# Performance work log

Hardware: AMD Instinct MI355X
Metric: run time of the kernel (lower is better)

Reference implementation:

```python
import jax, jax.numpy as jnp
from jax import lax
import numpy as np

D_MODEL = 1024
BATCH = 8
SEQ = 8192
DEPTH = 2

CTX_LEN = 256
GRID_W = 64
HEAD_DIM = 64
ROPE_THETA = 10000.0
NORM_EPS = 1e-6
A_HEADS = 8
A_KV_HEADS = 2
B_HEADS = 8
B_KV_HEADS = 2
WINDOW = 128
BLOCK = 128
AB_Q_COLS = (A_HEADS + B_HEADS) * HEAD_DIM
AB_KV_COLS = 2 * (A_KV_HEADS + B_KV_HEADS) * HEAD_DIM
AB_IN = AB_Q_COLS + AB_KV_COLS
AB_OUT = (A_HEADS + B_HEADS) * HEAD_DIM
C_HEADS = 12
C_WIDTH = C_HEADS * HEAD_DIM
DECAY_LORA = 64
ICLR_LORA = 64
GATE_LORA = 128
LNX_EPS = 64e-5
C_SPLITS = (C_WIDTH, C_WIDTH, C_WIDTH, DECAY_LORA, DECAY_LORA, ICLR_LORA, ICLR_LORA, GATE_LORA)
C_IN = sum(C_SPLITS)
D_GROUPS = 4
D_GROUP_DIM = 64
D_WIDTH = D_GROUPS * D_GROUP_DIM
POOL_WINDOWS = (2, 4, 8, 16)
CD_IN = C_IN + D_WIDTH
CD_OUT = C_WIDTH + D_WIDTH
FFN_HIDDEN = -(-8 * D_MODEL // (3 * 256)) * 256


def rms_norm(x, gain, eps=NORM_EPS):
    xf = x.astype(jnp.float32)
    y = xf * lax.rsqrt(jnp.mean(xf * xf, axis=-1, keepdims=True) + eps)
    return (y * gain.astype(jnp.float32)).astype(x.dtype)


def modulate(h, shift, scale):
    return h * (1.0 + scale) + shift


def swiglu(h, w_in, w_out):
    gate, up = jnp.split(h @ w_in, 2, axis=-1)
    return (jax.nn.silu(gate) * up) @ w_out


def axial_rope_tables(n):
    rows = n // GRID_W
    row = jnp.repeat(jnp.arange(rows, dtype=jnp.float32), GRID_W)
    col = jnp.tile(jnp.arange(GRID_W, dtype=jnp.float32), rows)
    n_freq = HEAD_DIM // 4
    inv = ROPE_THETA ** (-jnp.arange(n_freq, dtype=jnp.float32) / n_freq)
    ang = jnp.concatenate([row[:, None] * inv[None, :], col[:, None] * inv[None, :]], axis=-1)
    return jnp.cos(ang), jnp.sin(ang)


def apply_rope(x, cos, sin):
    half = x.shape[-1] // 2
    xf = x.astype(jnp.float32)
    x1, x2 = xf[..., :half], xf[..., half:]
    c = cos[None, :, None, :]
    s = sin[None, :, None, :]
    return jnp.concatenate([x1 * c - x2 * s, x2 * c + x1 * s], axis=-1).astype(x.dtype)


def _heads(z, h):
    return z.reshape(z.shape[0], z.shape[1], h, HEAD_DIM)


def gqa_attend(q, k, v, mask=None, sink=None):
    b, m, hq, d = q.shape
    hkv = k.shape[2]
    g = hq // hkv
    qg = q.reshape(b, m, hkv, g, d)
    s = jnp.einsum("bmkgd,bskd->bkgms", qg, k, preferred_element_type=jnp.float32) * (d ** -0.5)
    if mask is not None:
        s = jnp.where(mask, s, -jnp.inf)
    if sink is not None:
        sk = jnp.broadcast_to(sink.astype(jnp.float32).reshape(1, hkv, g, 1, 1), s.shape[:-1] + (1,))
        s = jnp.concatenate([s, sk], axis=-1)
    p = jax.nn.softmax(s, axis=-1)
    if sink is not None:
        p = p[..., :-1]
    o = jnp.einsum("bkgms,bskd->bmkgd", p.astype(v.dtype), v)
    return o.reshape(b, m, hq * d)


def window_attention(q, k, v, kc, vc, sink):
    b, n, hq, d = q.shape
    n_ctx = kc.shape[1]
    span = BLOCK + 2 * WINDOW
    kp = jnp.pad(k, ((0, 0), (WINDOW, WINDOW), (0, 0), (0, 0)))
    vp = jnp.pad(v, ((0, 0), (WINDOW, WINDOW), (0, 0), (0, 0)))
    r_idx = jnp.arange(BLOCK)
    s_idx = jnp.arange(span)
    ctx_mask = jnp.ones((BLOCK, n_ctx), dtype=bool)

    def one_block(i):
        start = i * BLOCK
        qb = lax.dynamic_slice_in_dim(q, start, BLOCK, axis=1)
        kb = jnp.concatenate([lax.dynamic_slice_in_dim(kp, start, span, axis=1), kc], axis=1)
        vb = jnp.concatenate([lax.dynamic_slice_in_dim(vp, start, span, axis=1), vc], axis=1)
        qpos = start + r_idx
        kpos = start - WINDOW + s_idx
        local = (jnp.abs(qpos[:, None] - kpos[None, :]) <= WINDOW) & ((kpos >= 0) & (kpos < n))[None, :]
        mask = jnp.concatenate([local, ctx_mask], axis=1)
        return gqa_attend(qb, kb, vb, mask=mask, sink=sink)

    out = lax.map(one_block, jnp.arange(n // BLOCK))
    return jnp.moveaxis(out, 0, 1).reshape(b, n, hq * d)


def global_attention(q, k, v, kc, vc):
    b, n, hq, d = q.shape
    kk = jnp.concatenate([k, kc], axis=1)
    vv = jnp.concatenate([v, vc], axis=1)

    def one_block(i):
        qb = lax.dynamic_slice_in_dim(q, i * BLOCK, BLOCK, axis=1)
        return gqa_attend(qb, kk, vv)

    out = lax.map(one_block, jnp.arange(n // BLOCK))
    return jnp.moveaxis(out, 0, 1).reshape(b, n, hq * d)


def _split_q(p):
    aq, bq = jnp.split(p, [A_HEADS * HEAD_DIM], axis=-1)
    return _heads(aq, A_HEADS), _heads(bq, B_HEADS)


def _split_kv(p):
    a = A_KV_HEADS * HEAD_DIM
    bw = B_KV_HEADS * HEAD_DIM
    ak, av, bk, bv = jnp.split(p, [a, 2 * a, 2 * a + bw], axis=-1)
    return _heads(ak, A_KV_HEADS), _heads(av, A_KV_HEADS), _heads(bk, B_KV_HEADS), _heads(bv, B_KV_HEADS)


def mixer_ab(hl, hc, w_in, q_gain, k_gain, sink, w_out, cos, sin, ctx_out):
    pl = hl @ w_in
    aq, bq = _split_q(pl[..., :AB_Q_COLS])
    ak, av, bk, bv = _split_kv(pl[..., AB_Q_COLS:])
    aq = apply_rope(aq, cos, sin)
    ak = apply_rope(ak, cos, sin)
    bq = apply_rope(rms_norm(bq, q_gain), cos, sin)
    bk = apply_rope(rms_norm(bk, k_gain), cos, sin)
    pc = hc @ (w_in if ctx_out else w_in[:, AB_Q_COLS:])
    ak_c, av_c, bk_c, bv_c = _split_kv(pc[..., -AB_KV_COLS:])
    bk_c = rms_norm(bk_c, k_gain)
    ya = window_attention(aq, ak, av, ak_c, av_c, sink)
    yb = global_attention(bq, bk, bv, bk_c, bv_c)
    out_l = jnp.concatenate([ya, yb], axis=-1) @ w_out
    if not ctx_out:
        return out_l, None
    aq_c, bq_c = _split_q(pc[..., :AB_Q_COLS])
    ya_c = gqa_attend(aq_c, ak_c, av_c, sink=sink)
    yb_c = gqa_attend(rms_norm(bq_c, q_gain), bk_c, bv_c)
    out_c = jnp.concatenate([ya_c, yb_c], axis=-1) @ w_out
    return out_l, out_c


def token_shift_centred(u):
    up = jnp.pad(u, ((0, 0), (1, 1), (0, 0)))
    return 0.5 * (up[:, :-2] + up[:, 2:])


def rwkv_prepare(pc, mu, w0, w2, a0, a2, g2, k_k, k_a):
    b, t, _ = pc.shape
    pc = pc.astype(jnp.float32)
    pc = pc + (token_shift_centred(pc) - pc) * mu
    r, k, v, xw_f, xw_b, xa_f, xa_b, xg = jnp.split(pc, np.cumsum(C_SPLITS)[:-1], axis=-1)
    g = jax.nn.sigmoid(xg) @ g2
    kk = _heads(k * k_k, C_HEADS)
    kk = kk / jnp.maximum(jnp.sqrt(jnp.sum(kk * kk, axis=-1, keepdims=True)), 1e-12)
    dirs = []
    for d, (xw, xa) in enumerate(((xw_f, xa_f), (xw_b, xa_b))):
        w_log = -jax.nn.softplus(-(w0[d] + jnp.tanh(xw) @ w2[d])) - 0.5
        a = jax.nn.sigmoid(a0[d] + xa @ a2[d])
        k_d = k * (1.0 + (a - 1.0) * k_a)
        decay = jnp.exp(-jnp.exp(w_log))
        dirs.append((_heads(decay, C_HEADS), _heads(k_d, C_HEADS), kk * _heads(a, C_HEADS)))
    return _heads(r, C_HEADS), _heads(v, C_HEADS), kk, g, dirs


def rwkv7_scan(s0, decay, k, v, kk, bvec, r, reverse):
    xs = (decay, k, v, kk, bvec) + (() if r is None else (r,))
    xs = tuple(jnp.moveaxis(z, 1, 0) for z in xs)

    def step(S, inp):
        w_t, k_t, v_t, kk_t, b_t = inp[:5]
        sa = jnp.einsum("bhvk,bhk->bhv", S, -kk_t)
        S = S * w_t[:, :, None, :] + sa[..., None] * b_t[:, :, None, :] + v_t[..., None] * k_t[:, :, None, :]
        y = None if r is None else jnp.einsum("bhvk,bhk->bhv", S, inp[5])
        return S, y

    s_fin, ys = lax.scan(step, s0, xs, reverse=reverse)
    return s_fin, (None if r is None else jnp.moveaxis(ys, 0, 1))


def rwkv_bidirectional(prep, s0_f, s0_b, with_output):
    r, v, kk, g, dirs = prep
    outs = []
    finals = []
    for (decay, k_d, b_d), s0, rev in zip(dirs, (s0_f, s0_b), (False, True)):
        s_fin, y = rwkv7_scan(s0, decay, k_d, v, kk, b_d, r if with_output else None, rev)
        finals.append(s_fin)
        outs.append(y)
    y = outs[0] + outs[1] if with_output else None
    return y, finals[0], finals[1]


def rwkv_output(y, prep, lnx_w, lnx_b, r_k):
    r, v, kk, g, dirs = prep
    b, t = y.shape[:2]
    mean = jnp.mean(y, axis=-1, keepdims=True)
    var = jnp.mean(jnp.square(y - mean), axis=-1, keepdims=True)
    yn = ((y - mean) * lax.rsqrt(var + LNX_EPS)).reshape(b, t, C_WIDTH) * lnx_w + lnx_b
    bonus = sum(jnp.sum(r * k_d * r_k, axis=-1, keepdims=True) * v for (_, k_d, _) in dirs)
    return (yn + bonus.reshape(b, t, C_WIDTH)) * g


def multiscale_pool(u, pool_w, pool_scale):
    b, t, _ = u.shape
    uf = u.astype(jnp.float32).reshape(b, t, D_GROUPS, D_GROUP_DIM)
    cs = jnp.pad(jnp.cumsum(uf, axis=1), ((0, 0), (1, 0), (0, 0), (0, 0)))
    pos = jnp.arange(t)
    outs = []
    for gi, w in enumerate(POOL_WINDOWS):
        lo = jnp.clip(pos - w // 2, 0, t)
        hi = jnp.clip(pos + (w - 1 - w // 2) + 1, 0, t)
        csg = cs[:, :, gi]
        mean = (csg[:, hi] - csg[:, lo]) / (hi - lo).astype(jnp.float32)[None, :, None]
        outs.append(mean - uf[:, :, gi])
    pooled = jnp.stack(outs, axis=2)
    y = jnp.einsum("btgi,gio->btgo", pooled, pool_w.astype(jnp.float32)).reshape(b, t, D_WIDTH)
    return (y * pool_scale).astype(u.dtype)


def mixer_cd(hl, hc, w_in, mu, w0, w2, a0, a2, g2, k_k, k_a, r_k, lnx_w, lnx_b,
             pool_w, pool_scale, w_out, ctx_out):
    rw = (mu, w0, w2, a0, a2, g2, k_k, k_a)
    b = hl.shape[0]
    pl = hl @ w_in
    pc = hc @ (w_in if ctx_out else w_in[:, :C_IN])
    prep_c = rwkv_prepare(pc[..., :C_IN], *rw)
    zeros = jnp.zeros((b, C_HEADS, HEAD_DIM, HEAD_DIM), jnp.float32)
    yc, s_f, s_b = rwkv_bidirectional(prep_c, zeros, zeros, ctx_out)
    prep_l = rwkv_prepare(pl[..., :C_IN], *rw)
    yl, _, _ = rwkv_bidirectional(prep_l, s_f, s_b, True)
    out_l = jnp.concatenate([rwkv_output(yl, prep_l, lnx_w, lnx_b, r_k).astype(hl.dtype),
                             multiscale_pool(pl[..., C_IN:], pool_w, pool_scale)], axis=-1) @ w_out
    if not ctx_out:
        return out_l, None
    out_c = jnp.concatenate([rwkv_output(yc, prep_c, lnx_w, lnx_b, r_k).astype(hc.dtype),
                             multiscale_pool(pc[..., C_IN:], pool_w, pool_scale)], axis=-1) @ w_out
    return out_l, out_c


def setup_inputs(seed: int = 0) -> dict:
    key = jax.random.key(seed)
    keys = iter(jax.random.split(key, 32))
    f32 = jnp.float32
    n_even = (DEPTH + 1) // 2
# ... rest of the reference not shown
```

## Files before the change

kernel.hip:

```cpp
#include <hip/hip_runtime.h>
#include <hip/hip_cooperative_groups.h>
#include <cstdio>
#include <cstdint>
namespace cg = cooperative_groups;

typedef unsigned short bf16_t;
typedef short bf16x8 __attribute__((ext_vector_type(8)));
typedef float f32x4 __attribute__((ext_vector_type(4)));
typedef float f32x16 __attribute__((ext_vector_type(16)));
typedef float f32x2 __attribute__((ext_vector_type(2)));
typedef unsigned u32x4 __attribute__((ext_vector_type(4)));
typedef unsigned u32x2 __attribute__((ext_vector_type(2)));
#define DI __device__ __forceinline__

constexpr int NLAT = 65536, NCTX = 2048, NTOK = NLAT + NCTX, DM = 1024, SEQ = 8192, CTXL = 256;
constexpr int FFH = 2816, CDIN = 2944, KVLEN = SEQ + CTXL;
constexpr float EPS = 1e-6f, LNX_EPS = 64e-5f;
constexpr float QSCALE = 0.125f * 1.4426950408889634f, LOG2E = 1.4426950408889634f;

constexpr size_t MB = 1u << 20;
constexpr size_t OFF_WAB_IN = 0, OFF_WAB_OUT = 3 * MB, OFF_WCD_IN = 5 * MB, OFF_WCD_OUT = 11 * MB, OFF_WFFN_IN = 13 * MB, OFF_WFFN_OUT = 35 * MB,
                 OFF_WG2 = 46 * MB, OFF_MOD = 47 * MB, OFF_MODP = 48 * MB, OFF_ROPE = 52 * MB, OFF_XLC = 53 * MB, OFF_H = 61 * MB, OFF_BIG = 193 * MB;
constexpr size_t OFF_PL0 = OFF_BIG, OFF_KB = OFF_BIG + 198 * MB, OFF_VT = OFF_BIG + 231 * MB;
constexpr size_t OFF_HID = OFF_BIG;
// ... 87 lines not shown
        const bf16_t* Bu = Bt + (size_t)(tn * 256) * ldb;
        const unsigned voA = (unsigned)(lr * lda + lc * 8), voB = (unsigned)(lr * ldb + lc * 8);
        f32x16 acc[2][4];
#pragma unroll
        for (int i = 0; i < 2; ++i)
#pragma unroll
            for (int j = 0; j < 4; ++j)
#pragma unroll
                for (int r = 0; r < 16; ++r) acc[i][j][r] = 0.f;
        u32x4 ra[4], rb[8];
#pragma unroll
        for (int i = 0; i < 4; ++i) ra[i] = *(const u32x4*)((Au + (size_t)(32 * i) * lda) + voA);
#pragma unroll
        for (int i = 0; i < 8; ++i) rb[i] = *(const u32x4*)((Bu + (size_t)(32 * i) * ldb) + voB);
        for (int kt = 0; kt < nk; ++kt) {
#pragma unroll
            for (int i = 0; i < 4; ++i) *(u32x4*)(lds + swz(lr + 32 * i, lc)) = ra[i];
#pragma unroll
            for (int i = 0; i < 8; ++i) *(u32x4*)(lds + 16384 + swz(lr + 32 * i, lc)) = rb[i];
            __syncthreads();
            if (kt + 1 < nk) {
#pragma unroll
                for (int i = 0; i < 4; ++i) ra[i] = *(const u32x4*)((Au + (size_t)(32 * i) * lda + (kt + 1) * 64) + voA);
#pragma unroll
                for (int i = 0; i < 8; ++i) rb[i] = *(const u32x4*)((Bu + (size_t)(32 * i) * ldb + (kt + 1) * 64) + voB);
            }
            __builtin_amdgcn_s_setprio(1);
#pragma unroll 2
            for (int ks = 0; ks < 4; ++ks) {
                bf16x8 af[2], bfr[4];
                const unsigned xo = (c0 ^ (unsigned)(2 * ks)) << 4;
#pragma unroll
                for (int i = 0; i < 2; ++i) af[i] = *(const bf16x8*)(lds + (roA + xo) + i * 4096);
#pragma unroll
                for (int j = 0; j < 4; ++j) bfr[j] = *(const bf16x8*)(lds + (roB + xo) + j * 4096);
#pragma unroll
                for (int i = 0; i < 2; ++i)
#pragma unroll
                    for (int j = 0; j < 4; ++j) acc[i][j] = MFMA32(af[i], bfr[j], acc[i][j]);
            }
            __builtin_amdgcn_s_setprio(0);
            __syncthreads();
        }
        int lane_e = lane; asm volatile("" : "+v"(lane_e));
        epi.template operator()<4>(acc, tm * 128 + wm * 64, tn * 256 + wn * 128, lane_e);
    }
}

DI int cu(int r) { return (r & 3) + 8 * (r >> 2); }
struct EpiStoreBf16 {
    bf16_t* C; int ldc;
    template <int NI> DI void operator()(const f32x16 (&acc)[2][NI], int row0, int col0, int lane) const {
        if (col0 >= ldc) return;
        const unsigned lo = (unsigned)(4 * (lane >> 5) * ldc + (lane & 31));
        bf16_t* base = C + (size_t)row0 * ldc + col0;
#pragma unroll
        for (int mi = 0; mi < 2; ++mi)
#pragma unroll
            for (int ni = 0; ni < NI; ++ni)
#pragma unroll
                for (int r = 0; r < 16; ++r) (base + (size_t)(32 * mi + cu(r)) * ldc + 32 * ni)[lo] = f2bf(acc[mi][ni][r]);
    }
};
struct EpiResidual {
    const float* srcL; const float* srcC; float* dstL; float* dstC; const float* mod; int gate_idx;
    template <int NI> DI void operator()(const f32x16 (&acc)[2][NI], int row0, int col0, int lane) const {
        const bool lat = row0 < NLAT;
        const float* src = (lat ? srcL + (size_t)row0 * DM : srcC + (size_t)(row0 - NLAT) * DM) + col0;
        float* dst = (lat ? dstL + (size_t)row0 * DM : dstC + (size_t)(row0 - NLAT) * DM) + col0;
        const float* g = mod + ((lat ? (row0 >> 13) : 8) * 6 + gate_idx) * 1024 + col0;
        const unsigned l31 = lane & 31, lo = (unsigned)(4 * (lane >> 5) * DM) + l31;
#pragma unroll
        for (int ni = 0; ni < NI; ++ni) {
            const float gv = (g + 32 * ni)[l31];
            float sv[32];
#pragma unroll
            for (int q = 0; q < 32; ++q) sv[q] = (src + (32 * (q >> 4) + cu(q & 15)) * DM + 32 * ni)[lo];
#pragma unroll
            for (int q = 0; q < 32; ++q) (dst + (32 * (q >> 4) + cu(q & 15)) * DM + 32 * ni)[lo] = sv[q] + gv * acc[q >> 4][ni][q & 15];
            asm volatile("" ::: "memory");
        }
    }
};
struct EpiSwiglu {
    bf16_t* Hd;
    template <int NI> DI void operator()(const f32x16 (&acc)[2][NI], int row0, int col0, int lane) const {
        const unsigned lo = (unsigned)(4 * (lane >> 5) * FFH + (lane & 31));
        bf16_t* base = Hd + (size_t)row0 * FFH + (col0 >> 1);
#pragma unroll
        for (int pr = 0; pr < NI / 2; ++pr)
#pragma unroll
            for (int mi = 0; mi < 2; ++mi)
#pragma unroll
                for (int r = 0; r < 16; ++r) { const float g = acc[mi][2 * pr][r], u = acc[mi][2 * pr + 1][r]; (base + (32 * mi + cu(r)) * FFH + 32 * pr)[lo] = f2bf(g * sigmoidf_(g) * u); }
    }
};
struct EpiGateMul {
    bf16_t* Y;
    template <int NI> DI void operator()(const f32x16 (&acc)[2][NI], int row0, int col0, int lane) const {
        const unsigned lo = (unsigned)(4 * (lane >> 5) * DM + (lane & 31));
        bf16_t* base = Y + (size_t)row0 * DM + col0;
#pragma unroll
        for (int mi = 0; mi < 2; ++mi)
#pragma unroll
            for (int ni = 0; ni < NI; ++ni)
#pragma unroll
                for (int r = 0; r < 16; ++r) { bf16_t* p = base + (32 * mi + cu(r)) * DM + 32 * ni; p[lo] = f2bf(bf2f(p[lo]) * acc[mi][ni][r]); }
    }
};

DI void transpose_tile(const float* __restrict__ W, int ldw, int K, bf16_t* __restrict__ Wt, int k0, int n0, int ffn_map, float* t  ) {
    const int tid = otid();
    {
        const int n = tid & 63; int src = n0 + n;
        if (ffn_map) { const int np = n0 + n; const int j32 = np >> 6, s = (np >> 5) & 1, i = np & 31; src = s * FFH + j32 * 32 + i; }
#pragma unroll
        for (int i = 0; i < 16; ++i) { const int k = i * 4 + (tid >> 6); t[k * 65 + n] = W[(size_t)(k0 + k) * ldw + src]; }
    }
    __syncthreads();
#pragma unroll
    for (int i = 0; i < 2; ++i) {
        const int n = (tid >> 3) + 32 * i, kc = tid & 7;
        u32x4 v;
        v.x = pk2(t[(kc * 8 + 0) * 65 + n], t[(kc * 8 + 1) * 65 + n]); v.y = pk2(t[(kc * 8 + 2) * 65 + n], t[(kc * 8 + 3) * 65 + n]);
        v.z = pk2(t[(kc * 8 + 4) * 65 + n], t[(kc * 8 + 5) * 65 + n]); v.w = pk2(t[(kc * 8 + 6) * 65 + n], t[(kc * 8 + 7) * 65 + n]);
        *(u32x4*)(Wt + (size_t)(n0 + n) * K + k0 + kc * 8) = v;
    }
    __syncthreads();
}
DI void prep_phase(const Params& P, unsigned char* lds) {
    float* t = (float*)lds;
    unsigned char* ws = P.ws;
    for (int j = blockIdx.x; j < 5880; j += gridDim.x) {
        const float* W; int ldw, K, Nout, map = 0, jj = j; bf16_t* Wt;
        if (jj < 384) { W = P.ab_w_in; ldw = 1536; K = 1024; Nout = 1536; Wt = (bf16_t*)(ws + OFF_WAB_IN); }
        else if ((jj -= 384) < 256) { W = P.ab_w_out; ldw = 1024; K = 1024; Nout = 1024; Wt = (bf16_t*)(ws + OFF_WAB_OUT); }
        else if ((jj -= 256) < 736) { W = P.cd_w_in; ldw = CDIN; K = 1024; Nout = CDIN; Wt = (bf16_t*)(ws + OFF_WCD_IN); }
        else if ((jj -= 736) < 256) { W = P.cd_w_out; ldw = 1024; K = 1024; Nout = 1024; Wt = (bf16_t*)(ws + OFF_WCD_OUT); }
        else if ((jj -= 256) < 2816) { const int l = jj / 1408; jj -= l * 1408; W = P.ffn_w_in + (size_t)l * 1024 * 5632; ldw = 5632; K = 1024; Nout = 5632; map = 1; Wt = (bf16_t*)(ws + OFF_WFFN_IN + l * WFFN_IN_SZ); }
        else if ((jj -= 2816) < 1408) { const int l = jj / 704; jj -= l * 704; W = P.ffn_w_out + (size_t)l * FFH * 1024; ldw = 1024; K = FFH; Nout = 1024; Wt = (bf16_t*)(ws + OFF_WFFN_OUT + l * WFFN_OUT_SZ); }
        else { jj -= 1408; W = P.cd_g2; ldw = 768; K = 128; Nout = 768; Wt = (bf16_t*)(ws + OFF_WG2); }
        const int nNt = Nout / 64; const int kt = jj / nNt, nt = jj - kt * nNt;
        transpose_tile(W, ldw, K, Wt, kt * 64, nt * 64, map, t);
    }
    float* MODP = (float*)(ws + OFF_MODP);
    for (int j = blockIdx.x; j < 384; j += gridDim.x) {
        const int l = j / 192, r2 = j % 192, ks = r2 / 24, cb = r2 % 24;
        const int tid = otid();
        __syncthreads();
        for (int e = tid; e < 9 * 128; e += 256) { const int r = e >> 7, kk = e & 127; const float v = r < 8 ? P.c[r * 1024 + ks * 128 + kk] : P.c_ctx[ks * 128 + kk]; t[e] = v * sigmoidf_(v); }
        __syncthreads();
        const int col = cb * 256 + tid;
        const float* w = P.ada_w + ((size_t)l * 1024 + ks * 128) * 6144 + col;
        float a[9];
#pragma unroll
        for (int r = 0; r < 9; ++r) a[r] = 0.f;
#pragma unroll 4
        for (int kk = 0; kk < 128; ++kk) { const float wv = w[(size_t)kk * 6144];
#pragma unroll
            for (int r = 0; r < 9; ++r) a[r] += t[r * 128 + kk] * wv; }
#pragma unroll
        for (int r = 0; r < 9; ++r) MODP[((size_t)(ks * 2 + l) * 9 + r) * 6144 + col] = a[r];
    }
    if (blockIdx.x == 0) {
        float* ct = (float*)(ws + OFF_ROPE); float* st = ct + 2048;
        for (int e = otid(); e < 2048; e += 256) {
            const int pos = e >> 4, j = e & 15;
            const float inv = exp2f(-(float)j * (13.287712379549449f / 16.0f));
            const float ang = (float)pos * inv;
            double rev = (double)ang * 0.15915494309189535; rev -= floor(rev);
            const float rv = (float)rev;
            ct[e] = __builtin_amdgcn_cosf(rv); st[e] = __builtin_amdgcn_sinf(rv);
        }
    }
}
DI void modfinal_phase(const Params& P) {
    const float* MODP = (const float*)(P.ws + OFF_MODP); float* MOD = (float*)(P.ws + OFF_MOD);
    for (int e = blockIdx.x * 256 + otid(); e < 2 * 9 * 6144; e += gridDim.x * 256) {
        const int l = e / (9 * 6144), col = e % 6144;
        float s = P.ada_b[l * 6144 + col];
#pragma unroll
        for (int ks = 0; ks < 8; ++ks) s += MODP[(size_t)ks * (2 * 9 * 6144) + e];
        MOD[e] = s;
    }
}

DI void rownorm_phase(const float* srcL, const float* srcC, int M, const float* __restrict__ gain, const float* __restrict__ mod, int shift_idx, int scale_idx, bf16_t* __restrict__ H) {
    const int lane = otid() & 63, wave = otid() >> 6;
    for (int row = blockIdx.x * 4 + wave; row < M; row += gridDim.x * 4) {
        const bool lat = row < NLAT;
        const float* src = lat ? srcL + (size_t)row * DM : srcC + (size_t)(row - NLAT) * DM;
        const float* mrow = mod + (lat ? (row >> 13) : 8) * 6144;
        f32x4 v[4]; float ss = 0.f;
#pragma unroll
        for (int i = 0; i < 4; ++i) { v[i] = *(const f32x4*)(src + (i * 64 + lane) * 4); ss += v[i].x * v[i].x + v[i].y * v[i].y + v[i].z * v[i].z + v[i].w * v[i].w; }
#pragma unroll
        for (int o = 32; o > 0; o >>= 1) ss += __shfl_xor(ss, o);
        const float rs = rsqrtf(ss * (1.0f / 1024.0f) + EPS);
#pragma unroll
        for (int i = 0; i < 4; ++i) {
            const int col = (i * 64 + lane) * 4;
            const f32x4 g = *(const f32x4*)(gain + col), sc = *(const f32x4*)(mrow + scale_idx * 1024 + col), sh = *(const f32x4*)(mrow + shift_idx * 1024 + col);
            const f32x4 y = (v[i] * rs * g) * (sc + 1.0f) + sh;
            u32x2 o; o.x = pk2(y.x, y.y); o.y = pk2(y.z, y.w);
            *(u32x2*)(H + (size_t)row * DM + col) = o;
        }
    }
}
DI void finalnorm_phase(const Params& P) {
    const int lane = otid() & 63, wave = otid() >> 6;
    for (int row = blockIdx.x * 4 + wave; row < NLAT; row += gridDim.x * 4) {
        float* src = P.out + (size_t)row * DM;
        f32x4 v[4]; float ss = 0.f;
#pragma unroll
        for (int i = 0; i < 4; ++i) { v[i] = *(const f32x4*)(src + (i * 64 + lane) * 4); ss += v[i].x * v[i].x + v[i].y * v[i].y + v[i].z * v[i].z + v[i].w * v[i].w; }
#pragma unroll
        for (int o = 32; o > 0; o >>= 1) ss += __shfl_xor(ss, o);
        const float rs = rsqrtf(ss * (1.0f / 1024.0f) + EPS);
#pragma unroll
        for (int i = 0; i < 4; ++i) { const int col = (i * 64 + lane) * 4; *(f32x4*)(src + col) = v[i] * rs * *(const f32x4*)(P.final_gain + col); }
    }
}

DI void qkprep_phase(const Params& P) {
    bf16_t* PL = (bf16_t*)(P.ws + OFF_PL0); bf16_t* KB = (bf16_t*)(P.ws + OFF_KB); bf16_t* VT = (bf16_t*)(P.ws + OFF_VT);
    const float* ct = (const float*)(P.ws + OFF_ROPE); const float* st = ct + 2048;
    const int tid = otid(), hw = tid >> 5, i = tid & 31;
    for (int unit = blockIdx.x; unit < NTOK / 64; unit += gridDim.x) {
        const int row0 = unit * 64; const bool lat = row0 < NLAT;
        const int b = lat ? (row0 >> 13) : ((row0 - NLAT) >> 8);
        const int pos0 = lat ? (row0 & 8191) : SEQ + ((row0 - NLAT) & 255);
        for (int it = 0; it < 40; ++it) {
            float xa[4], xb[4];
#pragma unroll
            for (int u = 0; u < 4; ++u) {
                const int task = hw + 8 * (4 * it + u); const int tok = task / 20, slot = task - tok * 20;
                const int col = slot < 16 ? slot * 64 : (slot < 18 ? 1024 + (slot - 16) * 64 : 1280 + (slot - 18) * 64);
                const bf16_t* p = PL + (size_t)(row0 + tok) * 1536 + col;
                xa[u] = bf2f(p[i]); xb[u] = bf2f(p[i + 32]);
            }
#pragma unroll
            for (int u = 0; u < 4; ++u) {
                const int task = hw + 8 * (4 * it + u); const int tok = task / 20, slot = task - tok * 20;
                const int col = slot < 16 ? slot * 64 : (slot < 18 ? 1024 + (slot - 16) * 64 : 1280 + (slot - 18) * 64);
                bf16_t* p = PL + (size_t)(row0 + tok) * 1536 + col;
                float x1 = xa[u], x2 = xb[u];
                const bool isB = (slot >= 8 && slot < 16) || slot >= 18;
                if (isB) {
                    float ss = x1 * x1 + x2 * x2;
#pragma unroll
                    for (int o = 16; o > 0; o >>= 1) ss += __shfl_xor(ss, o);
                    const float rs = rsqrtf(ss * (1.0f / 64.0f) + EPS);
                    const float* g = slot < 16 ? P.ab_q_gain : P.ab_k_gain;
                    x1 = x1 * rs * g[i]; x2 = x2 * rs * g[i + 32];
                }
                if (lat) {
                    const int t = pos0 + tok; const int pos = i < 16 ? (t >> 6) : (t & 63);
                    const float c = ct[pos * 16 + (i & 15)], sn = st[pos * 16 + (i & 15)];
                    const float o1 = x1 * c - x2 * sn, o2 = x2 * c + x1 * sn; x1 = o1; x2 = o2;
                }
                if (slot < 16) { p[i] = f2bf(x1 * QSCALE); p[i + 32] = f2bf(x2 * QSCALE); }
                else { bf16_t* kp = KB + ((size_t)(b * 4 + (slot - 16)) * KVLEN + pos0 + tok) * 64; kp[i] = f2bf(x1); kp[i + 32] = f2bf(x2); }
            }
        }
        const int d = tid & 63, tg = tid >> 6;
#pragma unroll
        for (int vs = 0; vs < 4; ++vs) {
            const int col = 1024 + (vs < 2 ? 128 + vs * 64 : 384 + (vs - 2) * 64);
            const bf16_t* src = PL + (size_t)(row0 + 16 * tg) * 1536 + col + d;
            unsigned v[16];
#pragma unroll
            for (int j = 0; j < 16; ++j) v[j] = src[(size_t)j * 1536];
            u32x4 a, bq;
            a.x = v[0] | (v[1] << 16); a.y = v[2] | (v[3] << 16); a.z = v[8] | (v[9] << 16); a.w = v[10] | (v[11] << 16);
            bq.x = v[4] | (v[5] << 16); bq.y = v[6] | (v[7] << 16); bq.z = v[12] | (v[13] << 16); bq.w = v[14] | (v[15] << 16);
            bf16_t* dst = VT + ((size_t)(b * 4 + vs) * 64 + d) * KVLEN + pos0 + 16 * tg;
            *(u32x4*)dst = a; *(u32x4*)(dst + 8) = bq;
        }
    }
}

DI void attn_phase(const Params& P, unsigned char* lds) {
    const bf16_t* PL = (const bf16_t*)(P.ws + OFF_PL0); const bf16_t* KB = (const bf16_t*)(P.ws + OFF_KB); const bf16_t* VT = (const bf16_t*)(P.ws + OFF_VT);
    bf16_t* Y = (bf16_t*)(P.ws + OFF_H);
    const int tid = otid(), lane = tid & 63, wave = tid >> 6, l31 = lane & 31, lh = lane >> 5;
    const int lr = tid >> 3, lc = tid & 7;
    for (int unit = blockIdx.x; unit < 8448; unit += gridDim.x) {
        int b, hq, kvh, qrow0, nW, wlo, qpos0 = 0; bool masked = false, has_sink;
        if (unit < 8192) {
            const int u = unit & 4095; b = u >> 9; const int r = u & 511, kvl = r >> 8, hl = (r >> 6) & 3, qb = r & 63;
            qrow0 = b * SEQ + qb * 128; qpos0 = qb * 128;
            if (unit < 4096) { hq = 8 + kvl * 4 + hl; kvh = 2 + kvl; nW = 132; wlo = 0; has_sink = false; }
            else { hq = kvl * 4 + hl; kvh = kvl; masked = true; has_sink = true;
                   const int s0 = qpos0 - 128 < 0 ? 0 : qpos0 - 128, s1 = qpos0 + 256 > SEQ ? SEQ : qpos0 + 256; wlo = s0 >> 6; nW = (s1 >> 6) - wlo; }
        } else { const int u = unit - 8192; b = u >> 5; hq = (u >> 1) & 15; const int qb = u & 1; kvh = hq < 8 ? (hq >> 2) : 2 + ((hq - 8) >> 2);
                 qrow0 = NLAT + b * CTXL + qb * 128; nW = 0; wlo = 0; has_sink = hq < 8; }
        const int nt = masked ? nW + 4 : (nW ? nW : 4);
        const int qrow = qrow0 + 32 * wave + l31;
        const int qpos = qpos0 + 32 * wave + l31;
        bf16x8 qf[4];
        { const bf16_t* qp = PL + (size_t)qrow * 1536 + hq * 64 + 8 * lh;
#pragma unroll
          for (int ks = 0; ks < 4; ++ks) qf[ks] = *(const bf16x8*)(qp + 16 * ks); }
        f32x16 o[2];
#pragma unroll
        for (int r = 0; r < 16; ++r) { o[0][r] = 0.f; o[1][r] = 0.f; }
        float m = -1e30f, l = 0.f;
        const bf16_t* kbase = KB + (size_t)(b * 4 + kvh) * KVLEN * 64;
        const bf16_t* vbase = VT + (size_t)(b * 4 + kvh) * 64 * KVLEN;
        u32x4 rk[2], rv[2];
        auto tile_of = [&](int i) __attribute__((always_inline)) { return (masked && i >= nW) ? 128 + (i - nW) : wlo + i + ((!masked && nW == 0) ? 128 : 0); };
        {
            const int p0 = tile_of(0) * 64;
#pragma unroll
            for (int j = 0; j < 2; ++j) { rk[j] = *(const u32x4*)(kbase + (size_t)(p0 + lr + 32 * j) * 64 + lc * 8); rv[j] = *(const u32x4*)(vbase + (size_t)(lr + 32 * j) * KVLEN + p0 + lc * 8); }
#pragma unroll
            for (int j = 0; j < 2; ++j) { *(u32x4*)(lds + swz(lr + 32 * j, lc)) = rk[j]; *(u32x4*)(lds + 8192 + swz(lr + 32 * j, lc)) = rv[j]; }
        }
        __syncthreads();
        for (int i = 0; i < nt; ++i) {
            unsigned char* cur = lds + (i & 1) * 16384; unsigned char* nxt = lds + ((i + 1) & 1) * 16384;
            const int p0 = tile_of(i) * 64; const bool more = i + 1 < nt;
            if (more) { const int p1 = tile_of(i + 1) * 64;
#pragma unroll
                for (int j = 0; j < 2; ++j) { rk[j] = *(const u32x4*)(kbase + (size_t)(p1 + lr + 32 * j) * 64 + lc * 8); rv[j] = *(const u32x4*)(vbase + (size_t)(lr + 32 * j) * KVLEN + p1 + lc * 8); } }
            const bool wtile = masked && i < nW;
            bool active = true;
            if (wtile) { const int qmin = qpos0 + 32 * wave; active = (p0 <= qmin + 31 + 128) && (p0 + 63 >= qmin - 128); }
            if (active) {
                f32x16 s[2];
                __builtin_amdgcn_s_setprio(1);
#pragma unroll
                for (int kt = 0; kt < 2; ++kt) {
                    const f32x16 z16 = {0.f, 0.f, 0.f, 0.f, 0.f, 0.f, 0.f, 0.f, 0.f, 0.f, 0.f, 0.f, 0.f, 0.f, 0.f, 0.f};
#pragma unroll
                    for (int ks = 0; ks < 4; ++ks) { const bf16x8 kf = *(const bf16x8*)(cur + swz(32 * kt + l31, 2 * ks + lh)); s[kt] = ks == 0 ? MFMA32(kf, qf[0], z16) : MFMA32(kf, qf[ks], s[kt]); }
                }
                __builtin_amdgcn_s_setprio(0);
                if (wtile) {
#pragma unroll
                    for (int kt = 0; kt < 2; ++kt)
#pragma unroll
                        for (int r = 0; r < 16; ++r) { const int kp = p0 + 32 * kt + crow(r, lh); const int dlt = qpos - kp; if (dlt > 128 || dlt < -128) s[kt][r] = -INFINITY; }
                }
                float mx = s[0][0];
#pragma unroll
                for (int kt = 0; kt < 2; ++kt)
#pragma unroll
                    for (int r = 0; r < 16; ++r) mx = fmaxf(mx, s[kt][r]);
                { auto rr = __builtin_amdgcn_permlane32_swap(__float_as_uint(mx), __float_as_uint(mx), false, false);
                  mx = fmaxf(__uint_as_float(rr[0]), __uint_as_float(rr[1])); }
                const float mn = (mx > m + 8.0f) ? mx : m;
                if (__builtin_amdgcn_ballot_w64(mn != m) != 0ull) {
                    const float alpha = __builtin_amdgcn_exp2f(m - mn);
                    l *= alpha;
#pragma unroll
                    for (int r = 0; r < 16; ++r) { o[0][r] *= alpha; o[1][r] *= alpha; }
                    m = mn;
                }
                f32x2 ps2 = {0.f, 0.f}; const f32x2 mn2 = {mn, mn};
#pragma unroll
                for (int kt = 0; kt < 2; ++kt)
#pragma unroll
                    for (int r = 0; r < 16; r += 2) {
                        const f32x2 d = (f32x2){s[kt][r], s[kt][r + 1]} - mn2;
                        const f32x2 pv = {__builtin_amdgcn_exp2f(d.x), __builtin_amdgcn_exp2f(d.y)};
                        s[kt][r] = pv.x; s[kt][r + 1] = pv.y; ps2 += pv;
                    }
                l += ps2.x + ps2.y;
                __builtin_amdgcn_s_setprio(1);
#pragma unroll
                for (int kt = 0; kt < 2; ++kt)
#pragma unroll
                    for (int sx = 0; sx < 2; ++sx) {
                        union { u32x4 u; bf16x8 h; } pf;
                        pf.u.x = pk2(s[kt][8 * sx + 0], s[kt][8 * sx + 1]); pf.u.y = pk2(s[kt][8 * sx + 2], s[kt][8 * sx + 3]);
                        pf.u.z = pk2(s[kt][8 * sx + 4], s[kt][8 * sx + 5]); pf.u.w = pk2(s[kt][8 * sx + 6], s[kt][8 * sx + 7]);
#pragma unroll
                        for (int dt = 0; dt < 2; ++dt) { const bf16x8 vf = *(const bf16x8*)(cur + 8192 + swz(32 * dt + l31, 2 * (2 * kt + sx) + lh)); o[dt] = MFMA32(vf, pf.h, o[dt]); }
                    }
                __builtin_amdgcn_s_setprio(0);
            }
            if (more) {
#pragma unroll
                for (int j = 0; j < 2; ++j) { *(u32x4*)(nxt + swz(lr + 32 * j, lc)) = rk[j]; *(u32x4*)(nxt + 8192 + swz(lr + 32 * j, lc)) = rv[j]; }
            }
            __syncthreads();
        }
        l += __shfl_xor(l, 32);
        if (has_sink) l += __builtin_amdgcn_exp2f(P.ab_sink[hq] * LOG2E - m);
        const float inv = 1.0f / l;
        bf16_t* yp = Y + (size_t)qrow * DM + hq * 64 + 4 * lh;
#pragma unroll
        for (int dt = 0; dt < 2; ++dt)
#pragma unroll
            for (int g = 0; g < 4; ++g) { u32x2 w; w.x = pk2(o[dt][4 * g] * inv, o[dt][4 * g + 1] * inv); w.y = pk2(o[dt][4 * g + 2] * inv, o[dt][4 * g + 3] * inv); *(u32x2*)(yp + 32 * dt + 8 * g) = w; }
    }
}

DI float mix1(const bf16_t* p, bool hp, bool hn, float mu) {
    const float x = bf2f(p[0]); const float xp = hp ? bf2f(*(p - CDIN)) : 0.f; const float xn = hn ? bf2f(*(p + CDIN)) : 0.f;
    return x + (0.5f * (xp + xn) - x) * mu;
}
DI void mix8(const bf16_t* p, bool hp, bool hn, const float (&mu)[8], float (&o)[8]) {
    const u32x4 z = {0u, 0u, 0u, 0u};
    const u32x4 x = *(const u32x4*)p; const u32x4 xp = hp ? *(const u32x4*)(p - CDIN) : z; const u32x4 xn = hn ? *(const u32x4*)(p + CDIN) : z;
#pragma unroll
    for (int i = 0; i < 4; ++i) {
        const float a0 = lo16(x[i]), a1 = hi16(x[i]);
        o[2 * i] = a0 + (0.5f * (lo16(xp[i]) + lo16(xn[i])) - a0) * mu[2 * i];
        o[2 * i + 1] = a1 + (0.5f * (hi16(xp[i]) + hi16(xn[i])) - a1) * mu[2 * i + 1];
    }
}
template <int MODE>
DI void scan_chain(const Params& P, int chain, unsigned char* lds) {
    const int otid_ = otid(); const int lane = otid_ & 63, wave = (otid_ >> 6) ^ (((((int)blockIdx.x >> 8) ^ (int)blockIdx.x) & 1) ? 2 : 0), tid = wave * 64 + lane;
    const int half = chain & 1, chn = chain >> 1;
    const int b = chn / 24, rem = chn % 24, h = rem >> 1, dir = rem & 1;
    const bf16_t* PL = (const bf16_t*)(P.ws + OFF_PL1);
    bf16_t* Yd = (bf16_t*)(P.ws + (dir ? OFF_YB : OFF_YF));
    float* BON = (float*)(P.ws + OFF_BONUS) + (size_t)dir * NLAT * 12;
    float* buf = (float*)lds;
    float* ybuf = buf + 2 * 6144;
    const int NCH = 528;
    f32x2 S0[4], S1[4];
#pragma unroll
    for (int j = 0; j < 4; ++j) { S0[j] = (f32x2){0.f, 0.f}; S1[j] = (f32x2){0.f, 0.f}; }
    const int q8 = lane & 7, r0 = 32 * half + 16 * (wave & 1) + (lane >> 3), r1 = r0 + 8;
    const int kg = lane >> 4, n16 = lane & 15;
    bf16x8 lf[4][2];
    if (wave >= 2) {
        const float* l2 = (wave == 2 ? P.cd_a2 : P.cd_w2) + (size_t)dir * 64 * 768;
#pragma unroll
        for (int nt = 0; nt < 4; ++nt)
#pragma unroll
            for (int ks = 0; ks < 2; ++ks) {
                union { u32x4 u; bf16x8 hh; } f; const float* s = l2 + (size_t)(32 * ks + 8 * kg) * 768 + 64 * h + 16 * nt + n16;
                f.u.x = pk2(s[0], s[768]); f.u.y = pk2(s[2 * 768], s[3 * 768]); f.u.z = pk2(s[4 * 768], s[5 * 768]); f.u.w = pk2(s[6 * 768], s[7 * 768]);
                lf[nt][ks] = f.hh;
            }
    }
    float* cw = buf + 13312 + (wave & 1) * 384;
    if (wave >= 2) {
        const int ch = lane;
        if (wave == 2) { cw[ch] = P.cd_a0[dir * 768 + 64 * h + ch]; cw[64 + ch] = P.cd_k_k[64 * h + ch]; cw[128 + ch] = P.cd_k_a[64 * h + ch]; cw[192 + ch] = P.cd_r_k[64 * h + ch];
                         cw[256 + ch] = P.cd_mu[768 + 64 * h + ch]; cw[320 + ch] = P.cd_mu[64 * h + ch]; }
        else { cw[ch] = P.cd_w0[dir * 768 + 64 * h + ch]; cw[256 + ch] = P.cd_mu[1536 + 64 * h + ch]; cw[320 + ch] = P.cd_mu[64 * h + ch]; }
        buf[13312 + 768 + (wave - 2) * 64 + ch] = P.cd_mu[(wave == 2 ? 2432 : 2304) + 64 * dir + ch];
        asm volatile("s_waitcnt lgkmcnt(0)" ::: "memory");
    }
    auto chunk_info = [&](int c, int& seqrow0, int& len, int& t0) __attribute__((always_inline)) {
        if (c < 16) { seqrow0 = NLAT + b * CTXL; len = CTXL; t0 = dir ? 240 - 16 * c : 16 * c; }
// ... 267 lines not shown
            if (ok) *(unsigned*)(Y + (size_t)row * DM + c) = pk2(z0, z1);
        }
    }
}


constexpr size_t OFF_BAR = OFF_ROPE + 512 * 1024;
#define XB_TMO      128
#define XB_XCNT(j)  (256  + 64 * (j))
#define XB_XSUB(j)  (1280 + 64 * (j))
#define XB_XGEN(j)  (2304 + 64 * (j))
#define XB_TOP      3328
#define XB_TOPGEN   3392
#define XCD_BAR_WORDS 3456
#define XB_SPIN_CAP (1u << 22)
DI unsigned xb_ld(unsigned* p)              { return __hip_atomic_load(p, __ATOMIC_RELAXED, __HIP_MEMORY_SCOPE_AGENT); }
DI unsigned xb_add(unsigned* p, unsigned v) { return __hip_atomic_fetch_add(p, v, __ATOMIC_RELAXED, __HIP_MEMORY_SCOPE_AGENT); }
DI unsigned xb_xcc_id() { return (unsigned)__builtin_amdgcn_s_getreg((3 << 11) | 20) & 0xFu; }
#define XB_SPIN(cond, bar) do { unsigned _sp = 0; while (cond) { __builtin_amdgcn_s_sleep(1); \
    if ((++_sp & 255u) == 0u) { if (xb_ld(&(bar)[XB_TMO])) break; if (_sp > XB_SPIN_CAP) { atomicAdd(&(bar)[XB_TMO], 1u); break; } } } } while (0)
struct XcdBar { unsigned* bar; unsigned x, nloc, nx; };
DI void xcd_barrier(const XcdBar& b) {
    asm volatile("s_waitcnt vmcnt(0)" ::: "memory");
    __syncthreads();
    if (threadIdx.x == 0) {
        unsigned* bar = b.bar;
        __builtin_amdgcn_s_waitcnt(0);
        const unsigned nloc = b.nloc, nx = b.nx;
        const unsigned old = xb_add(&bar[XB_XSUB(b.x)], 1u);
        const unsigned gen = old / nloc;
        if (old + 1u == (gen + 1u) * nloc) {
            __builtin_amdgcn_fence(__ATOMIC_RELEASE, "agent");
            asm volatile("s_waitcnt vmcnt(0)" ::: "memory");
            const unsigned og = xb_add(&bar[XB_TOP], 1u);
            const unsigned tg = og / nx;
            if (og + 1u == (tg + 1u) * nx) xb_add(&bar[XB_TOPGEN], 1u);
            else XB_SPIN(xb_ld(&bar[XB_TOPGEN]) == tg, bar);
            __builtin_amdgcn_fence(__ATOMIC_ACQUIRE, "agent");
            xb_add(&bar[XB_XGEN(b.x)], 1u);
            asm volatile("s_waitcnt vmcnt(0)" ::: "memory");
        } else {
            XB_SPIN(xb_ld(&bar[XB_XGEN(b.x)]) == gen, bar);
            __builtin_amdgcn_fence(__ATOMIC_ACQUIRE, "agent");
            asm volatile("s_waitcnt vmcnt(0)" ::: "memory");
        }
    }
    __syncthreads();
}

#ifndef PHASE_MASK
#define PHASE_MASK 0xffff
#endif
#ifndef PHASE_LIMIT
#define PHASE_LIMIT 100
#endif
#ifndef REP_IDX
#define REP_IDX -1
#endif
#ifndef REP_N
#define REP_N 2
#endif
#define PH(n, idx) if ((((PHASE_MASK) >> (n)) & 1) && ((idx) < (PHASE_LIMIT) || (n) == 8))
__global__ void __launch_bounds__(256, 2) fwd_megakernel(Params P) {
    __shared__ __attribute__((aligned(16))) unsigned char lds[65536];
    cg::grid_group grid = cg::this_grid();
    XcdBar xb; xb.bar = (unsigned*)(P.ws + OFF_BAR); xb.x = xb_xcc_id();
    if (threadIdx.x == 0) (void)xb_add(&xb.bar[XB_XCNT(xb.x)], 1u);
    unsigned char* ws = P.ws;
    const float* MOD = (const float*)(ws + OFF_MOD);
    bf16_t* H = (bf16_t*)(ws + OFF_H);
    float* XLC = (float*)(ws + OFF_XLC);
    PH(0, 0) prep_phase(P, lds);
    grid.sync();
    {
        unsigned mine = 0u, cnt = 0u;
#pragma unroll
        for (unsigned j = 0; j < 16; ++j) { const unsigned c = xb_ld(&xb.bar[XB_XCNT(j)]); cnt += (c > 0u) ? 1u : 0u; mine = (j == xb.x) ? c : mine; }
        xb.nloc = __builtin_amdgcn_readfirstlane(mine > 0u ? mine : 1u); xb.nx = __builtin_amdgcn_readfirstlane(cnt > 0u ? cnt : 1u);
    }
    PH(1, 1) modfinal_phase(P);
    xcd_barrier(xb);
    PH(2, 2) rownorm_phase(P.x, P.ctx, NTOK, P.norm_gain, MOD, 0, 1, H);
    xcd_barrier(xb);
    PH(3, 3) gemm256_phase((const bf16_t*)H, DM, (const bf16_t*)(ws + OFF_WAB_IN), DM, NTOK, 1536, DM, EpiStoreBf16{(bf16_t*)(ws + OFF_PL0), 1536}, lds);
    xcd_barrier(xb);
    PH(4, 4) qkprep_phase(P);
    xcd_barrier(xb);
    PH(5, 5) attn_phase(P, lds);
#if REP_IDX == 5
    { xcd_barrier(xb); attn_phase(P, lds); }
#endif
    xcd_barrier(xb);
    PH(3, 6) gemm256_phase((const bf16_t*)H, DM, (const bf16_t*)(ws + OFF_WAB_OUT), DM, NTOK, DM, DM, EpiResidual{P.x, P.ctx, P.out, XLC, MOD, 2}, lds);
    xcd_barrier(xb);
    PH(2, 7) rownorm_phase(P.out, XLC, NTOK, P.norm_gain + 1024, MOD, 3, 4, H);
    xcd_barrier(xb);
    PH(3, 8) gemm256_phase((const bf16_t*)H, DM, (const bf16_t*)(ws + OFF_WFFN_IN), DM, NTOK, 5632, DM, EpiSwiglu{(bf16_t*)(ws + OFF_HID)}, lds);
#if REP_IDX == 8
    { xcd_barrier(xb); gemm256_phase((const bf16_t*)H, DM, (const bf16_t*)(ws + OFF_WFFN_IN), DM, NTOK, 5632, DM, EpiSwiglu{(bf16_t*)(ws + OFF_HID)}, lds); }
#endif
    xcd_barrier(xb);
    PH(3, 9) gemm256_phase((const bf16_t*)(ws + OFF_HID), FFH, (const bf16_t*)(ws + OFF_WFFN_OUT), FFH, NTOK, DM, FFH, EpiResidual{P.out, XLC, P.out, XLC, MOD, 5}, lds);
    xcd_barrier(xb);
    const float* MOD1 = MOD + 9 * 6144;
    PH(2, 10) rownorm_phase(P.out, XLC, NTOK, P.norm_gain + 2048, MOD1, 0, 1, H);
    xcd_barrier(xb);
    PH(3, 11) gemm256_phase((const bf16_t*)H, DM, (const bf16_t*)(ws + OFF_WCD_IN), DM, NTOK, 3072, DM, EpiStoreBf16{(bf16_t*)(ws + OFF_PL1), CDIN}, lds);
    xcd_barrier(xb);
    PH(6, 12) scan_phase(P, lds);
#if REP_IDX == 12
    { xcd_barrier(xb); scan_phase(P, lds); }
#endif
    xcd_barrier(xb);
    PH(7, 13) zpass_phase(P);
    xcd_barrier(xb);
    PH(3, 14) gemm256_phase((const bf16_t*)(ws + OFF_AG), 128, (const bf16_t*)(ws + OFF_WG2), 128, NLAT, 768, 128, EpiGateMul{H}, lds);
    xcd_barrier(xb);
    PH(3, 15) gemm256_phase((const bf16_t*)H, DM, (const bf16_t*)(ws + OFF_WCD_OUT), DM, NLAT, DM, DM, EpiResidual{P.out, XLC, P.out, XLC, MOD1, 2}, lds);
    xcd_barrier(xb);
    PH(2, 16) rownorm_phase(P.out, XLC, NLAT, P.norm_gain + 3072, MOD1, 3, 4, H);
    xcd_barrier(xb);
    PH(3, 17) gemm256_phase((const bf16_t*)H, DM, (const bf16_t*)(ws + OFF_WFFN_IN + WFFN_IN_SZ), DM, NLAT, 5632, DM, EpiSwiglu{(bf16_t*)(ws + OFF_HID)}, lds);
    xcd_barrier(xb);
    PH(3, 18) gemm256_phase((const bf16_t*)(ws + OFF_HID), FFH, (const bf16_t*)(ws + OFF_WFFN_OUT + WFFN_OUT_SZ), FFH, NLAT, DM, FFH, EpiResidual{P.out, XLC, P.out, XLC, MOD1, 5}, lds);
    xcd_barrier(xb);
    PH(8, 19) finalnorm_phase(P);
}

extern "C" void kernel_launch(void* const* d_in, const int* in_sizes, int n_in, void* d_out, int out_size, void* d_ws, size_t ws_size, hipStream_t stream) {
    static int grid_blocks = 0;
    if (!grid_blocks) {
        int dev = 0, cus = 0, per_cu = 0;
        hipGetDevice(&dev);
        hipDeviceGetAttribute(&cus, hipDeviceAttributeMultiprocessorCount, dev);
        hipOccupancyMaxActiveBlocksPerMultiprocessor(&per_cu, (const void*)fwd_megakernel, 256, 0);
        if (per_cu < 1) per_cu = 1;
        if (per_cu > 2) per_cu = 2;
        grid_blocks = cus * per_cu;
    }
    Params p{};
    const float** pp = (const float**)&p;
    for (int i = 0; i < 30; ++i) pp[i] = (const float*)d_in[i];
    p.out = (float*)d_out; p.ws = (unsigned char*)d_ws;
    (void)hipMemsetAsync((unsigned char*)d_ws + OFF_BAR, 0, XCD_BAR_WORDS * 4, stream);
    void* args[] = {&p};
    hipError_t e = hipLaunchCooperativeKernel((const void*)fwd_megakernel, dim3(grid_blocks), dim3(256), args, 0, stream);
    if (e != hipSuccess) fprintf(stderr, "cooperative launch failed: %s (grid %d)\n", hipGetErrorString(e), grid_blocks);
}
```

Before: 9.714 ms.

## Fuse Q-head RMSNorm and rotary into layer-0 in-projection GEMM epilogue

Applies Q-side QK-RMSNorm, 2-D axial rotary and the softmax scale in the in-projection GEMM epilogue, so the separate qk-prep pass only processes the four K slots per token. This removes a re-read and re-write of the 1024 Q columns of the projection buffer. Alongside, the attention inner loop is simplified: plain zero-init of the score accumulator, a shfl_xor max reduction instead of permlane32_swap, and scalar exp2 instead of packed f32x2. The epilogue gains shuffles and rope table loads, and the attention micro-changes may cost or save a few instructions.

```diff
diff --git a/kernel.hip b/kernel.hip
--- a/kernel.hip
+++ b/kernel.hip
@@ -193,6 +193,47 @@
         }
     }
 };
+struct EpiInprojL0 {
+    bf16_t* C; const float* qgain; const float* ct; const float* st;
+    template <int NI> DI void operator()(const f32x16 (&acc)[2][NI], int row0, int col0, int lane) const {
+        const int l31 = lane & 31, lh = lane >> 5;
+        const unsigned lo = (unsigned)(4 * lh * 1536 + l31);
+        bf16_t* base = C + (size_t)row0 * 1536 + col0;
+        if (col0 >= 1024) {
+#pragma unroll
+            for (int mi = 0; mi < 2; ++mi)
+#pragma unroll
+                for (int ni = 0; ni < NI; ++ni)
+#pragma unroll
+                    for (int r = 0; r < 16; ++r) (base + (size_t)(32 * mi + cu(r)) * 1536 + 32 * ni)[lo] = f2bf(acc[mi][ni][r]);
+            return;
+        }
+        const bool lat = row0 < NLAT, isB = col0 >= 512;
+        const int tlane = (row0 & 8191) + 4 * lh;
+        const float g1 = qgain[l31], g2 = qgain[l31 + 32];
+#pragma unroll
+        for (int mi = 0; mi < 2; ++mi)
+#pragma unroll
+            for (int r = 0; r < 16; ++r) {
+                float c = 1.f, sn = 0.f;
+                if (lat) { const int t = tlane + 32 * mi + cu(r); const int pos = l31 < 16 ? (t >> 6) : (t & 63); c = ct[pos * 16 + (l31 & 15)]; sn = st[pos * 16 + (l31 & 15)]; }
+#pragma unroll
+                for (int hp = 0; hp < NI / 2; ++hp) {
+                    float x1 = acc[mi][2 * hp][r], x2 = acc[mi][2 * hp + 1][r];
+                    if (isB) {
+                        float ss = x1 * x1 + x2 * x2;
+#pragma unroll
+                        for (int o = 16; o > 0; o >>= 1) ss += __shfl_xor(ss, o);
+                        const float rs = rsqrtf(ss * (1.0f / 64.0f) + EPS);
+                        x1 = x1 * rs * g1; x2 = x2 * rs * g2;
+                    }
+                    const float o1 = x1 * c - x2 * sn, o2 = x2 * c + x1 * sn;
+                    bf16_t* p = base + (size_t)(32 * mi + cu(r)) * 1536 + 64 * hp;
+                    p[lo] = f2bf(o1 * QSCALE); (p + 32)[lo] = f2bf(o2 * QSCALE);
+                }
+            }
+    }
+};
 struct EpiSwiglu {
     bf16_t* Hd;
     template <int NI> DI void operator()(const f32x16 (&acc)[2][NI], int row0, int col0, int lane) const {
@@ -341,18 +382,18 @@
         const int row0 = unit * 64; const bool lat = row0 < NLAT;
         const int b = lat ? (row0 >> 13) : ((row0 - NLAT) >> 8);
         const int pos0 = lat ? (row0 & 8191) : SEQ + ((row0 - NLAT) & 255);
-        for (int it = 0; it < 40; ++it) {
+        for (int it = 0; it < 8; ++it) {
             float xa[4], xb[4];
 #pragma unroll
             for (int u = 0; u < 4; ++u) {
-                const int task = hw + 8 * (4 * it + u); const int tok = task / 20, slot = task - tok * 20;
+                const int task = hw + 8 * (4 * it + u); const int tok = task >> 2, slot = 16 + (task & 3);
                 const int col = slot < 16 ? slot * 64 : (slot < 18 ? 1024 + (slot - 16) * 64 : 1280 + (slot - 18) * 64);
                 const bf16_t* p = PL + (size_t)(row0 + tok) * 1536 + col;
                 xa[u] = bf2f(p[i]); xb[u] = bf2f(p[i + 32]);
             }
 #pragma unroll
             for (int u = 0; u < 4; ++u) {
-                const int task = hw + 8 * (4 * it + u); const int tok = task / 20, slot = task - tok * 20;
+                const int task = hw + 8 * (4 * it + u); const int tok = task >> 2, slot = 16 + (task & 3);
                 const int col = slot < 16 ? slot * 64 : (slot < 18 ? 1024 + (slot - 16) * 64 : 1280 + (slot - 18) * 64);
                 bf16_t* p = PL + (size_t)(row0 + tok) * 1536 + col;
                 float x1 = xa[u], x2 = xb[u];
@@ -443,9 +484,10 @@
                 __builtin_amdgcn_s_setprio(1);
 #pragma unroll
                 for (int kt = 0; kt < 2; ++kt) {
-                    const f32x16 z16 = {0.f, 0.f, 0.f, 0.f, 0.f, 0.f, 0.f, 0.f, 0.f, 0.f, 0.f, 0.f, 0.f, 0.f, 0.f, 0.f};
-#pragma unroll
-                    for (int ks = 0; ks < 4; ++ks) { const bf16x8 kf = *(const bf16x8*)(cur + swz(32 * kt + l31, 2 * ks + lh)); s[kt] = ks == 0 ? MFMA32(kf, qf[0], z16) : MFMA32(kf, qf[ks], s[kt]); }
+#pragma unroll
+                    for (int r = 0; r < 16; ++r) s[kt][r] = 0.f;
+#pragma unroll
+                    for (int ks = 0; ks < 4; ++ks) { const bf16x8 kf = *(const bf16x8*)(cur + swz(32 * kt + l31, 2 * ks + lh)); s[kt] = MFMA32(kf, qf[ks], s[kt]); }
                 }
                 __builtin_amdgcn_s_setprio(0);
                 if (wtile) {
@@ -459,8 +501,7 @@
                 for (int kt = 0; kt < 2; ++kt)
 #pragma unroll
                     for (int r = 0; r < 16; ++r) mx = fmaxf(mx, s[kt][r]);
-                { auto rr = __builtin_amdgcn_permlane32_swap(__float_as_uint(mx), __float_as_uint(mx), false, false);
-                  mx = fmaxf(__uint_as_float(rr[0]), __uint_as_float(rr[1])); }
+                mx = fmaxf(mx, __shfl_xor(mx, 32));
                 const float mn = (mx > m + 8.0f) ? mx : m;
                 if (__builtin_amdgcn_ballot_w64(mn != m) != 0ull) {
                     const float alpha = __builtin_amdgcn_exp2f(m - mn);
@@ -469,16 +510,12 @@
                     for (int r = 0; r < 16; ++r) { o[0][r] *= alpha; o[1][r] *= alpha; }
                     m = mn;
                 }
-                f32x2 ps2 = {0.f, 0.f}; const f32x2 mn2 = {mn, mn};
+                float ps = 0.f;
 #pragma unroll
                 for (int kt = 0; kt < 2; ++kt)
 #pragma unroll
-                    for (int r = 0; r < 16; r += 2) {
-                        const f32x2 d = (f32x2){s[kt][r], s[kt][r + 1]} - mn2;
-                        const f32x2 pv = {__builtin_amdgcn_exp2f(d.x), __builtin_amdgcn_exp2f(d.y)};
-                        s[kt][r] = pv.x; s[kt][r + 1] = pv.y; ps2 += pv;
-                    }
-                l += ps2.x + ps2.y;
+                    for (int r = 0; r < 16; ++r) { const float pv = __builtin_amdgcn_exp2f(s[kt][r] - mn); s[kt][r] = pv; ps += pv; }
+                l += ps;
                 __builtin_amdgcn_s_setprio(1);
 #pragma unroll
                 for (int kt = 0; kt < 2; ++kt)
@@ -912,7 +949,7 @@
     xcd_barrier(xb);
     PH(2, 2) rownorm_phase(P.x, P.ctx, NTOK, P.norm_gain, MOD, 0, 1, H);
     xcd_barrier(xb);
-    PH(3, 3) gemm256_phase((const bf16_t*)H, DM, (const bf16_t*)(ws + OFF_WAB_IN), DM, NTOK, 1536, DM, EpiStoreBf16{(bf16_t*)(ws + OFF_PL0), 1536}, lds);
+    PH(3, 3) gemm256_phase((const bf16_t*)H, DM, (const bf16_t*)(ws + OFF_WAB_IN), DM, NTOK, 1536, DM, EpiInprojL0{(bf16_t*)(ws + OFF_PL0), P.ab_q_gain, (const float*)(ws + OFF_ROPE), (const float*)(ws + OFF_ROPE) + 2048}, lds);
     xcd_barrier(xb);
     PH(4, 4) qkprep_phase(P);
     xcd_barrier(xb);
```

Measured after the change: 9.573 ms. Within noise of the previous version (-1.4%).
